# Kernel optimization log

Hardware: AMD Instinct MI355X
Metric: run time of the kernel (lower is better)

## Reference

```python
"""Hybrid decoder block: macaron SwiGLU pair around a parallel-branch token mixer.

The token mixer runs multi-head latent attention (DeepSeek-V3 style, low-rank q / kv
compression, decoupled shared rotary key) and a chunked gated DeltaNet (Qwen3-Next
style, short causal conv on q/k/v, per-head decay, gated output norm) on the same
normalised input. Both branches come from one combined input projection. Each branch
is projected to D_MODEL, the branches are merged by per-channel sigmoid gates computed
from the input, and one output projection follows. 16 learned meta tokens are
prepended and dropped at the end.

Inputs : x (BATCH, SEQ, D_MODEL) float32 plus parameters (per-layer ones stacked on a
         leading DEPTH axis).
Output : (BATCH, SEQ, D_MODEL).
"""
import math
import jax, jax.numpy as jnp
from jax import lax
import numpy as np

D_MODEL = 1024
BATCH = 4
SEQ = 4096
DEPTH = 1

N_META = 16
EPS = 1e-6
D_FF = 2816
MLA_HEADS = 8
MLA_Q_RANK = 256
MLA_KV_RANK = 128
MLA_NOPE = 64
MLA_ROPE = 32
MLA_V = 64
ROPE_THETA = 10000.0
Q_BLOCK = 128
GDN_HEADS = 8
GDN_DK = 64
GDN_DV = 64
CONV_K = 4
CHUNK = 64
SPLITS = (MLA_Q_RANK, MLA_KV_RANK, MLA_ROPE,
          GDN_HEADS * GDN_DK, GDN_HEADS * GDN_DK, GDN_HEADS * GDN_DV,
          GDN_HEADS, GDN_HEADS, GDN_HEADS * GDN_DV,
          D_MODEL, D_MODEL)
D_IN = sum(SPLITS)
GDN_CONV_CH = 2 * GDN_HEADS * GDN_DK + GDN_HEADS * GDN_DV


def rmsnorm(x, w):
    x32 = x.astype(jnp.float32)
    y = x32 * lax.rsqrt(jnp.mean(x32 * x32, axis=-1, keepdims=True) + EPS)
    return (y * w.astype(jnp.float32)).astype(x.dtype)


def swiglu(x, w_gate, w_up, w_down):
    return (jax.nn.silu(x @ w_gate) * (x @ w_up)) @ w_down


def rope_tables(length):
    pos = jnp.arange(length, dtype=jnp.float32)
    inv = ROPE_THETA ** (-jnp.arange(0, MLA_ROPE, 2, dtype=jnp.float32) / MLA_ROPE)
    ang = pos[:, None] * inv[None, :]
    return jnp.cos(ang), jnp.sin(ang)


def apply_rope(x, cos, sin):
    half = x.shape[-1] // 2
    x1 = x[..., :half].astype(jnp.float32)
    x2 = x[..., half:].astype(jnp.float32)
    out = jnp.concatenate([x1 * cos - x2 * sin, x2 * cos + x1 * sin], axis=-1)
    return out.astype(x.dtype)


def mla(c_q_raw, c_kv_raw, k_rope_raw, q_norm, w_uq, kv_norm, w_ukv):
    b, length, _ = c_q_raw.shape
    q = (rmsnorm(c_q_raw, q_norm) @ w_uq).reshape(b, length, MLA_HEADS, MLA_NOPE + MLA_ROPE)
    kv = (rmsnorm(c_kv_raw, kv_norm) @ w_ukv).reshape(b, length, MLA_HEADS, MLA_NOPE + MLA_V)
    q_nope, q_rope = q[..., :MLA_NOPE], q[..., MLA_NOPE:]
    k_nope, v = kv[..., :MLA_NOPE], kv[..., MLA_NOPE:]
    cos, sin = rope_tables(length)
    q_rope = apply_rope(q_rope, cos[:, None, :], sin[:, None, :])
    k_rope = apply_rope(k_rope_raw, cos, sin)
    scale = (MLA_NOPE + MLA_ROPE) ** -0.5
    n_blk = -(-length // Q_BLOCK)
    l_pad = n_blk * Q_BLOCK

    def to_blocks(t):
        t = jnp.pad(t, ((0, 0), (0, l_pad - length), (0, 0), (0, 0)))
        return t.reshape(b, n_blk, Q_BLOCK, MLA_HEADS, t.shape[-1]).transpose(1, 0, 2, 3, 4)

    qn_blocks = to_blocks(q_nope)
    qr_blocks = to_blocks(q_rope)
    starts = jnp.arange(n_blk, dtype=jnp.int32) * Q_BLOCK
    k_pos = jnp.arange(length, dtype=jnp.int32)

    def attend_block(args):
        qn_b, qr_b, start = args
        s = (jnp.einsum('bqhd,bkhd->bhqk', qn_b, k_nope)
             + jnp.einsum('bqhd,bkd->bhqk', qr_b, k_rope)).astype(jnp.float32) * scale
        q_pos = start + jnp.arange(Q_BLOCK, dtype=jnp.int32)
        causal = k_pos[None, :] <= q_pos[:, None]
        s = jnp.where(causal, s, -jnp.inf)
        p = jax.nn.softmax(s, axis=-1).astype(v.dtype)
        return jnp.einsum('bhqk,bkhd->bqhd', p, v)

    o = lax.map(attend_block, (qn_blocks, qr_blocks, starts))
    o = o.transpose(1, 0, 2, 3, 4).reshape(b, l_pad, MLA_HEADS * MLA_V)
    return o[:, :length]


def short_conv(x, w):
    ch = x.shape[-1]
    return lax.conv_general_dilated(
        x, w[:, None, :].astype(x.dtype), window_strides=(1,),
        padding=[(CONV_K - 1, 0)], dimension_numbers=('NWC', 'WIO', 'NWC'),
        feature_group_count=ch)


def l2norm(x):
    return x * lax.rsqrt(jnp.sum(x * x, axis=-1, keepdims=True) + EPS)


def gated_deltanet(q_raw, k_raw, v_raw, b_raw, a_raw, z_raw, conv_w, a_log, dt_bias, gdn_norm):
    b, length, _ = q_raw.shape
    dtype = q_raw.dtype
    qkv = jax.nn.silu(short_conv(jnp.concatenate([q_raw, k_raw, v_raw], axis=-1), conv_w))
    nq = GDN_HEADS * GDN_DK
    q = qkv[..., :nq].reshape(b, length, GDN_HEADS, GDN_DK).astype(jnp.float32)
    k = qkv[..., nq:2 * nq].reshape(b, length, GDN_HEADS, GDN_DK).astype(jnp.float32)
    v = qkv[..., 2 * nq:].reshape(b, length, GDN_HEADS, GDN_DV).astype(jnp.float32)
    q = l2norm(q) * (GDN_DK ** -0.5)
    k = l2norm(k)
    beta = jax.nn.sigmoid(b_raw.astype(jnp.float32))
    g = -jnp.exp(a_log.astype(jnp.float32)) * jax.nn.softplus(
        a_raw.astype(jnp.float32) + dt_bias.astype(jnp.float32))

    pad_front = (-N_META) % CHUNK
    lc = pad_front + length
    n_chunk = lc // CHUNK

    def to_chunks(t):
        t = jnp.pad(t, ((0, 0), (pad_front, 0)) + ((0, 0),) * (t.ndim - 2))
        t = t.reshape((b, n_chunk, CHUNK) + t.shape[2:])
        return jnp.moveaxis(t, 3, 1)

    qc, kc, vc = to_chunks(q), to_chunks(k), to_chunks(v)
    bc = to_chunks(beta)
    gc = jnp.cumsum(to_chunks(g), axis=-1)
    tri_incl = jnp.tril(jnp.ones((CHUNK, CHUNK), dtype=bool))
    tri_strict = jnp.tril(jnp.ones((CHUNK, CHUNK), dtype=bool), -1)
    diff = gc[..., :, None] - gc[..., None, :]
    decay = jnp.exp(jnp.where(tri_incl, diff, -jnp.inf))
    kb = kc * bc[..., None]
    lmat = jnp.where(tri_strict, jnp.einsum('bhncd,bhnsd->bhncs', kb, kc) * decay, 0.0)
    eye = jnp.eye(CHUNK, dtype=jnp.float32)
    tmat = lax.linalg.triangular_solve(eye + lmat, jnp.broadcast_to(eye, lmat.shape),
                                       left_side=True, lower=True)
    u_c = tmat @ (vc * bc[..., None])
    w_c = tmat @ (kb * jnp.exp(gc)[..., None])
    intra = jnp.einsum('bhncd,bhnsd->bhncs', qc, kc) * decay

    def step(state, inp):
        q_i, k_i, u_i, w_i, g_i, a_i = inp
        v_new = u_i - w_i @ state
        o_i = (q_i * jnp.exp(g_i)[..., None]) @ state + a_i @ v_new
        g_last = g_i[..., -1]
        k_dec = k_i * jnp.exp(g_last[..., None] - g_i)[..., None]
        state = state * jnp.exp(g_last)[..., None, None] + jnp.einsum('bhcd,bhce->bhde', k_dec, v_new)
        return state, o_i

    xs = tuple(jnp.moveaxis(t, 2, 0) for t in (qc, kc, u_c, w_c, gc, intra))
    s0 = jnp.zeros((b, GDN_HEADS, GDN_DK, GDN_DV), jnp.float32)
    _, o = lax.scan(step, s0, xs)
    o = o.transpose(1, 0, 3, 2, 4).reshape(b, lc, GDN_HEADS, GDN_DV)[:, pad_front:]
    z = z_raw.reshape(b, length, GDN_HEADS, GDN_DV).astype(jnp.float32)
    o = rmsnorm(o, gdn_norm) * jax.nn.silu(z)
    return o.reshape(b, length, GDN_HEADS * GDN_DV).astype(dtype)


def _w(k, shape, fan_in):
    return jax.random.normal(k, shape, jnp.float32) * (fan_in ** -0.5)


def _gain(k, shape):
    return 1.0 + 0.02 * jax.random.normal(k, shape, jnp.float32)


def setup_inputs(seed: int = 0) -> dict:
    key = jax.random.key(seed)
    ks = jax.random.split(key, 32)
    d = D_MODEL
    dt = jnp.exp(jax.random.uniform(ks[15], (DEPTH, GDN_HEADS), jnp.float32,
                                    minval=math.log(1e-3), maxval=math.log(1e-1)))
    return {
        'x': jax.random.normal(ks[0], (BATCH, SEQ, d), jnp.float32),
        'meta_tokens': jax.random.normal(ks[1], (N_META, d), jnp.float32),
        'ffn1_norm': _gain(ks[2], (DEPTH, d)),
        'ffn1_w_gate': _w(ks[3], (DEPTH, d, D_FF), d),
        'ffn1_w_up': _w(ks[4], (DEPTH, d, D_FF), d),
        'ffn1_w_down': _w(ks[5], (DEPTH, D_FF, d), D_FF),
        'mix_norm': _gain(ks[6], (DEPTH, d)),
        'w_in': _w(ks[7], (DEPTH, d, D_IN), d),
        'q_norm': _gain(ks[8], (DEPTH, MLA_Q_RANK)),
        'w_uq': _w(ks[9], (DEPTH, MLA_Q_RANK, MLA_HEADS * (MLA_NOPE + MLA_ROPE)), MLA_Q_RANK),
        'kv_norm': _gain(ks[10], (DEPTH, MLA_KV_RANK)),
        'w_ukv': _w(ks[11], (DEPTH, MLA_KV_RANK, MLA_HEADS * (MLA_NOPE + MLA_V)), MLA_KV_RANK),
        'w_mla_o': _w(ks[12], (DEPTH, MLA_HEADS * MLA_V, d), MLA_HEADS * MLA_V),
        'conv_w': _w(ks[13], (DEPTH, CONV_K, GDN_CONV_CH), CONV_K),
        'a_log': jnp.log(jax.random.uniform(ks[14], (DEPTH, GDN_HEADS), jnp.float32, minval=1.0, maxval=16.0)),
        'dt_bias': dt + jnp.log(-jnp.expm1(-dt)),
        'gdn_norm': _gain(ks[16], (DEPTH, GDN_DV)),
        'w_gdn_o': _w(ks[17], (DEPTH, GDN_HEADS * GDN_DV, d), GDN_HEADS * GDN_DV),
        'w_out': _w(ks[18], (DEPTH, d, d), d),
        'ffn2_norm': _gain(ks[19], (DEPTH, d)),
        'ffn2_w_gate': _w(ks[20], (DEPTH, d, D_FF), d),
        'ffn2_w_up': _w(ks[21], (DEPTH, d, D_FF), d),
        'ffn2_w_down': _w(ks[22], (DEPTH, D_FF, d), D_FF),
        'final_norm': _gain(ks[23], (d,)),
    }


def reference(x, meta_tokens, ffn1_norm, ffn1_w_gate, ffn1_w_up, ffn1_w_down, mix_norm, w_in,
              q_norm, w_uq, kv_norm, w_ukv, w_mla_o, conv_w, a_log, dt_bias, gdn_norm, w_gdn_o,
              w_out, ffn2_norm, ffn2_w_gate, ffn2_w_up, ffn2_w_down, final_norm):
    b = x.shape[0]
    meta = jnp.broadcast_to(meta_tokens[None].astype(x.dtype), (b, N_META, D_MODEL))
    h = jnp.concatenate([meta, x], axis=1)
    split_points = [int(p) for p in np.cumsum(SPLITS)[:-1]]
    for l in range(DEPTH):
        h = h + 0.5 * swiglu(rmsnorm(h, ffn1_norm[l]), ffn1_w_gate[l], ffn1_w_up[l], ffn1_w_down[l])
        u = rmsnorm(h, mix_norm[l])
        (c_q, c_kv, k_rope, g_q, g_k, g_v, g_b, g_a, g_z,
         gate_mla, gate_gdn) = jnp.split(u @ w_in[l], split_points, axis=-1)
        y_mla = mla(c_q, c_kv, k_rope, q_norm[l], w_uq[l], kv_norm[l], w_ukv[l]) @ w_mla_o[l]
        y_gdn = gated_deltanet(g_q, g_k, g_v, g_b, g_a, g_z, conv_w[l], a_log[l], dt_bias[l],
                               gdn_norm[l]) @ w_gdn_o[l]
        merged = jax.nn.sigmoid(gate_mla) * y_mla + jax.nn.sigmoid(gate_gdn) * y_gdn
        h = h + merged @ w_out[l]
        h = h + 0.5 * swiglu(rmsnorm(h, ffn2_norm[l]), ffn2_w_gate[l], ffn2_w_up[l], ffn2_w_down[l])
    return rmsnorm(h, final_norm)[:, N_META:]
```

## Files before the change

### kernel.hip

```cpp
#include <hip/hip_runtime.h>
#include <hip/hip_cooperative_groups.h>
#include <stdint.h>
#include <stdio.h>
namespace cg = cooperative_groups;

#ifndef MULTI
#define MULTI 0
#endif

#define DI __device__ __forceinline__
typedef unsigned short u16;
typedef short bf16x8 __attribute__((ext_vector_type(8)));
typedef short s16x4 __attribute__((ext_vector_type(4)));
typedef float f32x16 __attribute__((ext_vector_type(16)));
typedef __bf16 bf2_t __attribute__((ext_vector_type(2)));
typedef float f2_t __attribute__((ext_vector_type(2)));

#define MFMA(a, b, c) __builtin_amdgcn_mfma_f32_32x32x16_bf16((a), (b), (c), 0, 0, 0)
#define MFMAF(a, b, c) __builtin_amdgcn_mfma_f32_32x32x2f32((a), (b), (c), 0, 0, 0)

constexpr int NB = 4, L = 4112, T = NB * L, MP = 16640, NRT = 65, LP = 4160;
constexpr int NTHR = 512, HALF_SMEM = 74240;
constexpr int NCH = 65, NJOBS = 32 * NCH;
constexpr int NATT = 33 * 32;
// ... 89 lines not shown
}
DI bf16x8 perm_read(const u16* m, int row, int ld, int ks, int hh) {
  const u16* q = m + row * ld + 16 * ks + 4 * hh;
  uint2 lo = *(const uint2*)q;
  uint2 hi = *(const uint2*)(q + 8);
  uint4 u = {lo.x, lo.y, hi.x, hi.y};
  return __builtin_bit_cast(bf16x8, u);
}

DI float row_reduce32(float (&v)[32], int lane) {
#pragma unroll
  for (int k = 0; k < 16; ++k) { bool up = lane & 16; float send = up ? v[k] : v[k + 16]; float keep = up ? v[k + 16] : v[k]; v[k] = keep + __shfl_xor(send, 16); }
#pragma unroll
  for (int k = 0; k < 8; ++k) { bool up = lane & 8; float send = up ? v[k] : v[k + 8]; float keep = up ? v[k + 8] : v[k]; v[k] = keep + __shfl_xor(send, 8); }
#pragma unroll
  for (int k = 0; k < 4; ++k) { bool up = lane & 4; float send = up ? v[k] : v[k + 4]; float keep = up ? v[k + 4] : v[k]; v[k] = keep + __shfl_xor(send, 4); }
#pragma unroll
  for (int k = 0; k < 2; ++k) { bool up = lane & 2; float send = up ? v[k] : v[k + 2]; float keep = up ? v[k + 2] : v[k]; v[k] = keep + __shfl_xor(send, 2); }
  { bool up = lane & 1; float send = up ? v[0] : v[1]; float keep = up ? v[1] : v[0]; v[0] = keep + __shfl_xor(send, 1); }
  return v[0];
}

struct RsReq { float* rs; const float* ssq; int nslots; float invn; };
DI void rs_part(const RsReq& q, int row0) {
  const int tid = threadIdx.x;
  if (tid < 256) {
    const float* s = q.ssq + (size_t)(row0 + tid) * q.nslots;
    float a = 0.f;
    if (q.nslots == 16) {
      const float4 v0 = *(const float4*)s, v1 = *(const float4*)(s + 4), v2 = *(const float4*)(s + 8), v3 = *(const float4*)(s + 12);
      a = ((v0.x + v0.y) + (v0.z + v0.w)) + ((v1.x + v1.y) + (v1.z + v1.w)) + ((v2.x + v2.y) + (v2.z + v2.w)) + ((v3.x + v3.y) + (v3.z + v3.w));
    } else if (q.nslots == 4) {
      const float4 v0 = *(const float4*)s;
      a = (v0.x + v0.y) + (v0.z + v0.w);
    } else {
      const float2 v0 = *(const float2*)s;
      a = v0.x + v0.y;
    }
    q.rs[tid] = rsqrtf(a * q.invn + EPS);
  }
}

template <int AMODE>
DI void gemm_accum(f32x16 (&acc)[4][2], u16* lds, const P& p, const u16* A, int lda, const float* normw,
                   const u16* Bt, int ldb, int K, int row0, int col0, RsReq rq = RsReq{nullptr, nullptr, 0, 0.f}) {
  int tid = threadIdx.x;
  asm volatile("" : "+v"(tid));
  const int lane = tid & 63, w = tid >> 6, wm = w >> 2, wn = w & 3, l32 = lane & 31, hh = lane >> 5;
  int nk = K >> 6;
  asm volatile("" : "+s"(nk));
  int mvalid = (T - (row0 + wm * 128) + 31) >> 5;
  mvalid = mvalid < 0 ? 0 : (mvalid > 4 ? 4 : mvalid);
  uint4 ra0, ra1, ra2, ra3, rb0, rb1, rb2, rb3;
  float4 fa0, fa1, fa2, fa3, fa4, fa5, fa6, fa7;
  float4 nw;
  const int ldr = tid >> 3, ldkc = tid & 7;
  const char* Abase = (const char*)(A + (size_t)row0 * lda);
  const char* Bbase = (const char*)(Bt + (size_t)col0 * ldb);
  const unsigned aoff = (unsigned)(ldr * lda + ldkc * 8) * 2u, astep = (unsigned)(64 * lda) * 2u;
  const unsigned boff = (unsigned)(ldr * ldb + ldkc * 8) * 2u, bstep = (unsigned)(64 * ldb) * 2u;
  const int fr = tid >> 4, fkc = tid & 15;
#define LA_(i) (*(const uint4*)(Abase + (size_t)kt__ * 128 + (aoff + (unsigned)(i) * astep)))
#define LB_(i) (*(const uint4*)(Bbase + (size_t)kt__ * 128 + (boff + (unsigned)(i) * bstep)))
#define LF_(i) (*(const float4*)(hrow(p, (row0 + fr + 32 * (i)) < T ? (row0 + fr + 32 * (i)) : T - 1) + kt__ * 64 + fkc * 4))
#define G_LOAD(kt_)                                                                                       \
  {                                                                                                       \
    const int kt__ = (kt_);                                                                               \
    if (AMODE == 0) { ra0 = LA_(0); ra1 = LA_(1); ra2 = LA_(2); ra3 = LA_(3); }                           \
    else {                                                                                                \
      fa0 = LF_(0); fa1 = LF_(1); fa2 = LF_(2); fa3 = LF_(3); fa4 = LF_(4); fa5 = LF_(5); fa6 = LF_(6); fa7 = LF_(7); \
      nw = *(const float4*)(normw + kt__ * 64 + fkc * 4);                                                 \
    }                                                                                                     \
    rb0 = LB_(0); rb1 = LB_(1); rb2 = LB_(2); rb3 = LB_(3);                                               \
  }
#define SA_(i, v) *(uint4*)(As_ + (ldr + 64 * (i)) * LDT + ldkc * 8) = (v)
#define SB_(i, v) *(uint4*)(Bs_ + (ldr + 64 * (i)) * LDT + ldkc * 8) = (v)
#define SF_(i, f) { uint2 v_ = {pk2((f).x * nw.x, (f).y * nw.y), pk2((f).z * nw.z, (f).w * nw.w)}; *(uint2*)(As_ + (fr + 32 * (i)) * LDT + fkc * 4) = v_; }
#define S_STORE(st_)                                                                                      \
  {                                                                                                       \
    u16* As_ = lds + (st_) * STAGE;                                                                       \
    u16* Bs_ = As_ + 256 * LDT;                                                                           \
    if (AMODE == 0) { SA_(0, ra0); SA_(1, ra1); SA_(2, ra2); SA_(3, ra3); }                               \
    else { SF_(0, fa0) SF_(1, fa1) SF_(2, fa2) SF_(3, fa3) SF_(4, fa4) SF_(5, fa5) SF_(6, fa6) SF_(7, fa7) } \
    SB_(0, rb0); SB_(1, rb1); SB_(2, rb2); SB_(3, rb3);                                                   \
  }
  asm volatile("" ::: "memory");
  __builtin_amdgcn_sched_barrier(0);
  if (AMODE == 1 || row0 + 256 <= T) {
#define PIECE_STORE(i, st_)                                                                               \
  {                                                                                                       \
    u16* As_ = lds + (st_) * STAGE;                                                                       \
    u16* Bs_ = As_ + 256 * LDT;                                                                           \
    if (AMODE == 0) {                                                                                     \
      if ((i) == 0) SA_(0, ra0); if ((i) == 1) SA_(1, ra1); if ((i) == 2) SA_(2, ra2); if ((i) == 3) SA_(3, ra3); \
      if ((i) == 4) SB_(0, rb0); if ((i) == 5) SB_(1, rb1); if ((i) == 6) SB_(2, rb2); if ((i) == 7) SB_(3, rb3); \
    } else {                                                                                              \
      if ((i) == 0) { SF_(0, fa0) SB_(0, rb0); } if ((i) == 1) { SF_(1, fa1) SB_(1, rb1); }               \
      if ((i) == 2) { SF_(2, fa2) SB_(2, rb2); } if ((i) == 3) { SF_(3, fa3) SB_(3, rb3); }               \
      if ((i) == 4) SF_(4, fa4) if ((i) == 5) SF_(5, fa5) if ((i) == 6) SF_(6, fa6) if ((i) == 7) SF_(7, fa7) \
    }                                                                                                     \
  }
#define PIECE_LOAD(i, kt_)                                                                                \
  {                                                                                                       \
    const int kt__ = (kt_);                                                                               \
    if (AMODE == 0) {                                                                                     \
      if ((i) == 0) ra0 = LA_(0); if ((i) == 1) ra1 = LA_(1); if ((i) == 2) ra2 = LA_(2); if ((i) == 3) ra3 = LA_(3); \
      if ((i) == 4) rb0 = LB_(0); if ((i) == 5) rb1 = LB_(1); if ((i) == 6) rb2 = LB_(2); if ((i) == 7) rb3 = LB_(3); \
    } else {                                                                                              \
      if ((i) == 0) { fa0 = LF_(0); rb0 = LB_(0); } if ((i) == 1) { fa1 = LF_(1); rb1 = LB_(1); }         \
      if ((i) == 2) { fa2 = LF_(2); rb2 = LB_(2); } if ((i) == 3) { fa3 = LF_(3); rb3 = LB_(3); }         \
      if ((i) == 4) fa4 = LF_(4); if ((i) == 5) fa5 = LF_(5); if ((i) == 6) fa6 = LF_(6);                 \
      if ((i) == 7) { fa7 = LF_(7); nw = *(const float4*)(normw + kt__ * 64 + fkc * 4); }                 \
    }                                                                                                     \
  }
#define K_PIPE_PRO                                                                                       \
    G_LOAD(0);                                                                                            \
    if (rq.rs) rs_part(rq, row0);                                                                         \
    S_STORE(0);                                                                                           \
    G_LOAD(nk > 1 ? 1 : 0);                                                                               \
    __syncthreads();                                                                                      \
    int kt = 0;
#define K_BODY(HFN, DOLOAD)                                                                               \
    {                                                                                                     \
      const u16* As = lds + (kt & 1) * STAGE;                                                             \
      const u16* Bs = As + 256 * LDT;                                                                     \
      const u16* ap = As + (wm * 128 + l32) * LDT + hh * 8;                                               \
      const u16* bp = Bs + (wn * 64 + l32) * LDT + hh * 8;                                                \
      const int nst = (kt + 1) & 1;                                                                       \
      const int ktn = kt + 2 < nk ? kt + 2 : nk - 1;                                                      \
      bf16x8 af[2][2], bq[2][2];                                                                          \
      bq[0][0] = *(const bf16x8*)(bp);                                                                    \
      bq[0][1] = *(const bf16x8*)(bp + 32 * LDT);                                                         \
      af[0][0] = *(const bf16x8*)(ap);                                                                    \
      af[0][1] = *(const bf16x8*)(ap + 32 * LDT);                                                         \
      _Pragma("unroll") for (int sq = 0; sq < 4 * (HFN); ++sq) {                                          \
        const int st = (HFN) == 2 ? sq : 2 * sq;                                  \
        const int ks = st >> 1, hf = st & 1, cur = sq & 1, nxt = cur ^ 1;                                 \
        if (sq + 1 < 4 * (HFN)) {                                                                         \
          const int st2 = (HFN) == 2 ? sq + 1 : 2 * (sq + 1);                                             \
          const int ks2 = st2 >> 1, hf2 = st2 & 1;                                                        \
          af[nxt][0] = *(const bf16x8*)(ap + (hf2 * 2 + 0) * 32 * LDT + ks2 * 16);                        \
          af[nxt][1] = *(const bf16x8*)(ap + (hf2 * 2 + 1) * 32 * LDT + ks2 * 16);                        \
          if (hf2 == 0) {                                                                                 \
            bq[ks2 & 1][0] = *(const bf16x8*)(bp + ks2 * 16);                                             \
            bq[ks2 & 1][1] = *(const bf16x8*)(bp + 32 * LDT + ks2 * 16);                                  \
          }                                                                                               \
        }                                                                                                 \
        if ((HFN) == 2) { PIECE_STORE(sq, nst) if (DOLOAD) PIECE_LOAD(sq, ktn) }                          \
        else { PIECE_STORE(2 * sq, nst) PIECE_STORE(2 * sq + 1, nst) if (DOLOAD) { PIECE_LOAD(2 * sq, ktn) PIECE_LOAD(2 * sq + 1, ktn) } } \
        acc[hf * 2 + 0][0] = MFMA(af[cur][0], bq[ks & 1][0], acc[hf * 2 + 0][0]);                         \
        acc[hf * 2 + 0][1] = MFMA(af[cur][0], bq[ks & 1][1], acc[hf * 2 + 0][1]);                         \
        acc[hf * 2 + 1][0] = MFMA(af[cur][1], bq[ks & 1][0], acc[hf * 2 + 1][0]);                         \
        acc[hf * 2 + 1][1] = MFMA(af[cur][1], bq[ks & 1][1], acc[hf * 2 + 1][1]);                         \
        __builtin_amdgcn_sched_barrier(0);                                                                \
      }                                                                                                   \
      __syncthreads();                                                                                    \
    }
#define K_PIPE(HFN) K_PIPE_PRO for (; kt < nk - 2; ++kt) K_BODY(HFN, 1) for (; kt < nk; ++kt) K_BODY(HFN, 0)
    K_PIPE(2)
  } else {
    K_PIPE(1)
  }
#undef K_PIPE
#undef K_PIPE_PRO
#undef K_BODY
#undef PIECE_STORE
#undef PIECE_LOAD
  asm volatile("" ::: "memory");
  __builtin_amdgcn_sched_barrier(0);
#undef G_LOAD
#undef S_STORE
#undef LA_
#undef LB_
#undef LF_
#undef SA_
#undef SB_
#undef SF_
}

DI void zero_acc(f32x16 (&acc)[4][2]) {
#pragma unroll
  for (int i = 0; i < 4; ++i)
#pragma unroll
    for (int j = 0; j < 2; ++j)
#pragma unroll
      for (int r = 0; r < 16; ++r) acc[i][j][r] = 0.f;
}

#define EPI_SETUP
#define TILE_SETUP int tid_ = threadIdx.x; asm volatile("" : "+v"(tid_)); const int lane = tid_ & 63, w = tid_ >> 6, wm = w >> 2, wn = w & 3, l32 = lane & 31, hh = lane >> 5; (void)wn; (void)l32; (void)lane; (void)wm; (void)hh;
#define LROW(mt, r) (wm * 128 + (mt) * 32 + 8 * ((r) >> 2) + 4 * hh + ((r) & 3))

DI void tile_map(int it, int nct, int& rt, int& ct) {
  const int G = gridDim.x, k = it / G, b = it - k * G;
  const int per = G >> 3;
  const int o = ((G & 7) == 0 && (k + 1) * G <= 65 * nct) ? k * G + (b & 7) * per + (b >> 3) : it;
  const int nmain = 64 * nct;
  if (o >= nmain) { rt = 64; ct = o - nmain; return; }
  const int pw = 8 * 64;
  const int pnl = o / pw, w = (nct - pnl * 8) < 8 ? (nct - pnl * 8) : 8;
  const int oo = o - pnl * pw;
  rt = oo / w;
  ct = pnl * 8 + (oo - rt * w);
}

struct TrDesc { const float* src; int ldw; int K; int nvalid; int nk; int nn; u16* dst; int mode; };
DI int tr_drow(int n, int mode) {
  if (mode == 0) return n;
  return 128 * (n >> 6) + 64 * ((n & 63) >> 5) + 32 * (mode - 1) + (n & 31);
}
DI bool tr_try(int& it, const TrDesc& d, float* ts) {
  const int n = d.nk * d.nn;
  if (it >= n) { it -= n; return false; }
  const int kt = it % d.nk, nt = it / d.nk, k0 = kt * 64, n0 = nt * 64, tid = otid() & 255;
  __syncthreads();
  {
    float tv[16];
    const int nn = tid & 63, nc = n0 + nn;
#pragma unroll
    for (int i = 0; i < 16; ++i) { const int kk = i * 4 + (tid >> 6); tv[i] = nc < d.nvalid ? d.src[(size_t)(k0 + kk) * d.ldw + nc] : 0.f; }
#pragma unroll
    for (int i = 0; i < 16; ++i) { const int kk = i * 4 + (tid >> 6); ts[kk * 65 + nn] = tv[i]; }
  }
  __syncthreads();
#pragma unroll
  for (int i = 0; i < 2; ++i) {
    const int idx = tid + 256 * i, nn = idx >> 3, c = idx & 7;
    float e[8];
#pragma unroll
    for (int j = 0; j < 8; ++j) e[j] = ts[(c * 8 + j) * 65 + nn];
    uint4 o = {pk2(e[0], e[1]), pk2(e[2], e[3]), pk2(e[4], e[5]), pk2(e[6], e[7])};
    *(uint4*)(d.dst + (size_t)tr_drow(n0 + nn, d.mode) * d.K + k0 + c * 8) = o;
  }
  return true;
}

DI void phase0(const P& p, unsigned char* smem) {
  const int tid = otid(), lane = tid & 63, w = tid >> 6, half = (__builtin_amdgcn_readfirstlane(tid >> 8) & 1);
  const int bid = obid();
  float* ts = (float*)(smem + half * HALF_SMEM);
  const int NT0 = 704 * 3 + 640 + 256 * 2 + 48 + 32 + 128 * 2 + 256;
  for (int ip = bid; ip < NT0 / 2; ip += gridDim.x) {
    int it = 2 * ip + half;
    if (tr_try(it, TrDesc{p.wg1, 2816, 1024, 2816, 16, 44, WSP(u16, OFF_W1T), 1}, ts)) continue;
    if (tr_try(it, TrDesc{p.wu1, 2816, 1024, 2816, 16, 44, WSP(u16, OFF_W1T), 2}, ts)) continue;
    if (tr_try(it, TrDesc{p.wd1, 1024, 2816, 1024, 44, 16, WSP(u16, OFF_W2T), 0}, ts)) continue;
    if (tr_try(it, TrDesc{p.win, 4528, 1024, 2480, 16, 40, WSP(u16, OFF_WIN), 0}, ts)) continue;
    if (tr_try(it, TrDesc{p.win + 2480, 4528, 1024, 1024, 16, 16, WSP(u16, OFF_WGM), 0}, ts)) continue;
    if (tr_try(it, TrDesc{p.win + 3504, 4528, 1024, 1024, 16, 16, WSP(u16, OFF_WGG), 0}, ts)) continue;
    if (tr_try(it, TrDesc{p.wuq, 768, 256, 768, 4, 12, WSP(u16, OFF_WUQ), 0}, ts)) continue;
    if (tr_try(it, TrDesc{p.wukv, 1024, 128, 1024, 2, 16, WSP(u16, OFF_WUKV), 0}, ts)) continue;
    if (tr_try(it, TrDesc{p.wmo, 1024, 512, 1024, 8, 16, WSP(u16, OFF_WMO), 0}, ts)) continue;
    if (tr_try(it, TrDesc{p.wgo, 1024, 512, 1024, 8, 16, WSP(u16, OFF_WGO), 0}, ts)) continue;
    if (tr_try(it, TrDesc{p.wout, 1024, 1024, 1024, 16, 16, WSP(u16, OFF_WOUT), 0}, ts)) continue;
  }
  u16* hb = WSP(u16, OFF_HB);
  float* ssq0 = WSP(float, OFF_SSQ0);
  {
    float4 g4[4];
#pragma unroll
    for (int i = 0; i < 4; ++i) g4[i] = *(const float4*)(p.n1 + lane * 4 + 256 * i);
    for (int r0 = (bid * 8 + w) * 4; r0 < T; r0 += gridDim.x * 8 * 4) {
      float4 v[4][4];
#pragma unroll
      for (int q = 0; q < 4; ++q) {
        const float* src = xrow(p, r0 + q);
#pragma unroll
        for (int i = 0; i < 4; ++i) v[q][i] = *(const float4*)(src + lane * 4 + 256 * i);
      }
#pragma unroll
      for (int q = 0; q < 4; ++q) {
        float ss = 0.f;
#pragma unroll
        for (int i = 0; i < 4; ++i) {
          const float4 x4 = v[q][i];
          ss += x4.x * x4.x + x4.y * x4.y + x4.z * x4.z + x4.w * x4.w;
          uint2 o = {pk2(x4.x * g4[i].x, x4.y * g4[i].y), pk2(x4.z * g4[i].z, x4.w * g4[i].w)};
          *(uint2*)(hb + (size_t)(r0 + q) * 1024 + lane * 4 + 256 * i) = o;
        }
#pragma unroll
        for (int m = 32; m >= 1; m >>= 1) ss += __shfl_xor(ss, m);
        if (lane < 16) ssq0[(size_t)(r0 + q) * 16 + lane] = lane == 0 ? ss : 0.f;
      }
    }
  }
  float* cosT = WSP(float, OFF_ROPE);
  float* sinT = cosT + L * 16;
  for (int idx = bid * NTHR + tid; idx < L * 16; idx += gridDim.x * NTHR) {
    int pos = idx >> 4, i = idx & 15;
    double inv = 1.0;
    const double rr = 0.5623413251903491;
    for (int j = 0; j < i; ++j) inv *= rr;
    float ang = (float)pos * (float)inv;
    double q = (double)ang * 0.15915494309189535;
    q -= __builtin_rint(q);
    float fr = (float)q;
    ((float2*)cosT)[idx] = make_float2(__builtin_amdgcn_cosf(fr), __builtin_amdgcn_sinf(fr));
    (void)sinT;
  }
  if (bid == 0 && tid == 0) *WSP(int, OFF_CNT) = 0;
}

DI void phase_gateup(const P& p, unsigned char* smem, const u16* Wt, const float* ssq) {
  u16* lds = (u16*)smem;
  float* rs = (float*)(smem + RS_OFF);
  const u16* hb = WSP(u16, OFF_HB);
  u16* act = WSP(u16, OFF_X);
// ... 260 lines not shown
        pm = pm >= L ? pm - L : pm;
      }
    } else {
#pragma unroll
      for (int mt = 0; mt < 4; ++mt)
#pragma unroll
        for (int r = 0; r < 16; ++r) {
          const int lr = LROW(mt, r), row = row0 + lr;
          qb[(unsigned)(row * 768 + col)] = f2bf(acc[mt][nt][r] * rs[lr] * QSCALE);
          if ((r & 3) == 3) { asm volatile("" ::: "memory"); __builtin_amdgcn_sched_barrier(0); }
        }
    }
  }
}
DI void up_kv_tile(const P& p, unsigned char* smem, int tile) {
  u16* lds = (u16*)smem;
  float* rs = (float*)(smem + RS_OFF);
  const int ct = tile % 4, rt = tile / 4, row0 = rt * 256, col0 = ct * 256;
  u16* kn = WSP(u16, OFF_KN);
  u16* vt = WSP(u16, OFF_VT);
  __syncthreads();
  f32x16 acc[4][2];
  zero_acc(acc);
  gemm_accum<0>(acc, lds, p, WSP(u16, OFF_PROJA) + 256, 2048, nullptr, WSP(u16, OFF_WUKV), 128, 128, row0, col0, RsReq{rs, WSP(float, OFF_SSQKV), 2, 1.f / 128.f});
  TILE_SETUP
  const int g64 = ct * 4 + wn, head = g64 >> 1;
  if ((g64 & 1) == 0) {
#pragma unroll
    for (int nt = 0; nt < 2; ++nt)
#pragma unroll
      for (int mt = 0; mt < 4; ++mt)
#pragma unroll
        for (int r = 0; r < 16; ++r) {
          const int lr = LROW(mt, r), row = row0 + lr;
          kn[(unsigned)(row * 512 + head * 64 + nt * 32 + l32)] = f2bf(acc[mt][nt][r] * rs[lr]);
          if ((r & 3) == 3) { asm volatile("" ::: "memory"); __builtin_amdgcn_sched_barrier(0); }
        }
  } else {
    const int rbase = row0 + wm * 128 + 4 * hh;
    const int b0 = rbase / L, bnd = (b0 + 1) * L;
    u16* vbase = vt + (size_t)(head * 64 + l32) * LP;
#pragma unroll
    for (int nt = 0; nt < 2; ++nt)
#pragma unroll
      for (int mt = 0; mt < 4; ++mt)
#pragma unroll
        for (int g = 0; g < 4; ++g) {
          const int row = rbase + mt * 32 + 8 * g, lr = row - row0;
          if (row < T) {
            const int b = row >= bnd ? b0 + 1 : b0, t = row - b * L;
            const unsigned off = (unsigned)((b * 512 + nt * 32) * LP + t);
            uint2 o = {pk2(acc[mt][nt][4 * g] * rs[lr], acc[mt][nt][4 * g + 1] * rs[lr + 1]),
                       pk2(acc[mt][nt][4 * g + 2] * rs[lr + 2], acc[mt][nt][4 * g + 3] * rs[lr + 3])};
            *(uint2*)(vbase + off) = o;
          }
          asm volatile("" ::: "memory");
          __builtin_amdgcn_sched_barrier(0);
        }
  }
}

DI void gdn_prep(const P& p, unsigned char* smem, int job) {
  const int tid = threadIdx.x, lane = tid & 63, w = tid >> 6, l32 = lane & 31, hh = lane >> 5;
  const int n = job % NCH, bh = job / NCH, hd = bh & 7, b = bh >> 3;
  float* qs = (float*)smem;
  float* ks = qs + 64 * 65;
  float* vs = ks + 64 * 65;
  float* Ls = vs + 64 * 65;
  float* gcs = Ls + 4096;
  float* betas = gcs + 64;
  float* egs = betas + 64;
  const u16* projA = WSP(u16, OFF_PROJA);
  const float* ba = WSP(float, OFF_BA);
  u16* cbase = WSP(u16, OFF_Y) + (size_t)job * 20480;
  u16* uT = cbase;
  u16* wnm = cbase + 4096;
  u16* qg = cbase + 8192;
  u16* intra = cbase + 12288;
  u16* kdT = cbase + 16384;
  const int t0 = 64 * n - 48;
  __syncthreads();
  {
    const int d = tid & 63, tg = tid >> 6;
    const int tb = t0 + tg * 8;
#pragma unroll
    for (int part = 0; part < 3; ++part) {
      const int ch = part * 512 + hd * 64 + d;
      const int col = 416 + ch;
      const float w0 = p.convw[ch], w1 = p.convw[1536 + ch], w2 = p.convw[2 * 1536 + ch], w3 = p.convw[3 * 1536 + ch];
      float* dst = part == 0 ? qs : (part == 1 ? ks : vs);
      auto ld = [&](int t) __attribute__((always_inline)) -> float { const float v_ = bf2f(projA[(size_t)(b * L + (t >= 0 ? t : 0)) * 2048 + col]); return t >= 0 ? v_ : 0.f; };
      float x0 = ld(tb - 3), x1 = ld(tb - 2), x2 = ld(tb - 1);
#pragma unroll
      for (int c = 0; c < 8; ++c) {
        const int t = tb + c;
        const float x3 = ld(t);
        const float y = w0 * x0 + w1 * x1 + w2 * x2 + w3 * x3;
        dst[(tg * 8 + c) * 65 + d] = t >= 0 ? fsilu(y) : 0.f;
        x0 = x1; x1 = x2; x2 = x3;
      }
    }
  }
  if (tid < 64) {
    const int t = t0 + tid;
    float beta = 0.f, g = 0.f;
    if (t >= 0) {
      const size_t row = (size_t)(b * L + t);
      const float braw = ba[row * 16 + hd], araw = ba[row * 16 + 8 + hd];
      beta = fsigmoid(braw);
      const float xx = araw + p.dtb[hd];
      const float sp = xx > 20.f ? xx : __logf(1.f + __expf(xx));
      g = -__expf(p.alog[hd]) * sp;
    }
    float gc = g;
#pragma unroll
    for (int off = 1; off < 64; off <<= 1) { float o = __shfl_up(gc, off); if (lane >= off) gc += o; }
    gcs[tid] = gc;
    betas[tid] = beta;
    egs[tid] = __expf(gc);
  }
  __syncthreads();
  if (tid < 256) {
    const int row = tid >> 2, q4 = tid & 3;
    float sq = 0.f, sk = 0.f;
#pragma unroll
    for (int j = 0; j < 16; ++j) { float a = qs[row * 65 + q4 * 16 + j], c = ks[row * 65 + q4 * 16 + j]; sq += a * a; sk += c * c; }
    sq += __shfl_xor(sq, 1); sq += __shfl_xor(sq, 2);
    sk += __shfl_xor(sk, 1); sk += __shfl_xor(sk, 2);
    const float fq = rsqrtf(sq + EPS) * 0.125f, fk = rsqrtf(sk + EPS);
#pragma unroll
    for (int j = 0; j < 16; ++j) { qs[row * 65 + q4 * 16 + j] *= fq; ks[row * 65 + q4 * 16 + j] *= fk; }
  }
  __syncthreads();
  {
    const int prod = w >> 2, mi = (w >> 1) & 1, ni = w & 1;
    f32x16 am;
#pragma unroll
    for (int r = 0; r < 16; ++r) am[r] = 0.f;
    if (!(mi == 0 && ni == 1)) {
      const float* ar_ = (prod == 0 ? ks : qs) + (32 * mi + l32) * 65 + hh;
      const float* kc_ = ks + (32 * ni + l32) * 65 + hh;
#pragma unroll 8
      for (int s2 = 0; s2 < 32; ++s2) am = MFMAF(ar_[2 * s2], kc_[2 * s2], am);
    }
#pragma unroll
    for (int r = 0; r < 16; ++r) {
      const int i = 32 * mi + 8 * (r >> 2) + 4 * hh + (r & 3), j = 32 * ni + l32;
      const float dec = i >= j ? __expf(gcs[i] - gcs[j]) : 0.f;
      if (prod == 0) Ls[i * 64 + j] = i > j ? am[r] * betas[i] * dec : 0.f;
      else intra[i * 64 + j] = f2bf(i >= j ? am[r] * dec : 0.f);
    }
  }
  __syncthreads();
  {
    const int col = tid & 63, part = (tid >> 6) & 3;
    const float glast = gcs[63];
    if (tid < 256) {
#pragma unroll 8
      for (int ii = 0; ii < 16; ++ii) { const int i = part * 16 + ii; qg[i * 64 + col] = f2bf(qs[i * 65 + col] * egs[i]); }
    } else {
#pragma unroll
      for (int c2 = 0; c2 < 2; ++c2) {
        const int c8 = part * 2 + c2;
        float e[8];
#pragma unroll
        for (int j = 0; j < 8; ++j) { const int i = c8 * 8 + j; e[j] = ks[i * 65 + col] * __expf(glast - gcs[i]); }
        uint4 o = {pk2(e[0], e[1]), pk2(e[2], e[3]), pk2(e[4], e[5]), pk2(e[6], e[7])};
        *(uint4*)(kdT + col * 64 + c8 * 8) = o;
      }
    }
    if (tid == 128) WSP(float, OFF_DEC)[job] = expf(glast);
  }
  __syncthreads();
  {
    const int col = tid & 63;
    const bool isw = (tid & 127) >= 64;
    float* xs = isw ? ks : vs;
    float* dbuf = qs;
    if (tid < 128) {
      float X[32];
#pragma unroll
      for (int i = 0; i < 32; ++i) {
        float rhs = xs[i * 65 + col] * betas[i];
        if (isw) rhs *= egs[i];
        float a0 = rhs, a1 = 0.f, a2 = 0.f, a3 = 0.f;
        const float* lrow = Ls + i * 64;
#pragma unroll
        for (int j4 = 0; j4 < (i >> 2); ++j4) {
          const float4 l4 = *(const float4*)(lrow + 4 * j4);
          a0 -= l4.x * X[4 * j4];
          a1 -= l4.y * X[4 * j4 + 1];
          a2 -= l4.z * X[4 * j4 + 2];
          a3 -= l4.w * X[4 * j4 + 3];
        }
        if ((i & 3) >= 1) a0 -= lrow[(i & ~3)] * X[(i & ~3)];
        if ((i & 3) >= 2) a1 -= lrow[(i & ~3) + 1] * X[(i & ~3) + 1];
        if ((i & 3) >= 3) a2 -= lrow[(i & ~3) + 2] * X[(i & ~3) + 2];
        X[i] = (a0 + a1) + (a2 + a3);
        xs[i * 65 + col] = X[i];
        if ((i & 3) == 3) asm volatile("" ::: "memory");
      }
      if (!isw) {
#pragma unroll
        for (int c8 = 0; c8 < 4; ++c8) {
          uint4 o = {pk2(X[c8 * 8], X[c8 * 8 + 1]), pk2(X[c8 * 8 + 2], X[c8 * 8 + 3]), pk2(X[c8 * 8 + 4], X[c8 * 8 + 5]), pk2(X[c8 * 8 + 6], X[c8 * 8 + 7])};
          *(uint4*)(uT + col * 64 + c8 * 8) = o;
        }
      } else {
        u16* wp = wnm + col;
#pragma unroll
        for (int i = 0; i < 32; ++i) { wp[i * 64] = f2bf(-X[i]); if ((i & 7) == 7) asm volatile("" ::: "memory"); }
      }
    }
    __syncthreads();
    {
      const int c = tid & 127, rg = tid >> 7;
      const float* xq = (c < 64 ? vs : ks) + (c & 63);
      float d[8];
#pragma unroll
      for (int e = 0; e < 8; ++e) d[e] = 0.f;
#pragma unroll
      for (int j4 = 0; j4 < 8; ++j4) {
        const float x0 = xq[(4 * j4) * 65], x1 = xq[(4 * j4 + 1) * 65], x2 = xq[(4 * j4 + 2) * 65], x3 = xq[(4 * j4 + 3) * 65];
#pragma unroll
        for (int e = 0; e < 8; ++e) {
          const float4 l4 = *(const float4*)(Ls + (32 + 8 * rg + e) * 64 + 4 * j4);
          d[e] += l4.x * x0 + l4.y * x1 + l4.z * x2 + l4.w * x3;
        }
      }
#pragma unroll
      for (int e = 0; e < 8; ++e) dbuf[(8 * rg + e) * 128 + c] = d[e];
    }
    __syncthreads();
    if (tid < 128) {
      float X[32];
#pragma unroll
      for (int ii = 0; ii < 32; ++ii) {
        const int i = 32 + ii;
        float rhs = xs[i * 65 + col] * betas[i];
        if (isw) rhs *= egs[i];
        float a0 = rhs - dbuf[ii * 128 + tid], a1 = 0.f, a2 = 0.f, a3 = 0.f;
        const float* lrow = Ls + i * 64 + 32;
#pragma unroll
        for (int j4 = 0; j4 < (ii >> 2); ++j4) {
          const float4 l4 = *(const float4*)(lrow + 4 * j4);
          a0 -= l4.x * X[4 * j4];
          a1 -= l4.y * X[4 * j4 + 1];
          a2 -= l4.z * X[4 * j4 + 2];
          a3 -= l4.w * X[4 * j4 + 3];
        }
        if ((ii & 3) >= 1) a0 -= lrow[(ii & ~3)] * X[(ii & ~3)];
        if ((ii & 3) >= 2) a1 -= lrow[(ii & ~3) + 1] * X[(ii & ~3) + 1];
        if ((ii & 3) >= 3) a2 -= lrow[(ii & ~3) + 2] * X[(ii & ~3) + 2];
        X[ii] = (a0 + a1) + (a2 + a3);
        if ((ii & 3) == 3) asm volatile("" ::: "memory");
      }
      if (!isw) {
#pragma unroll
        for (int c8 = 0; c8 < 4; ++c8) {
          uint4 o = {pk2(X[c8 * 8], X[c8 * 8 + 1]), pk2(X[c8 * 8 + 2], X[c8 * 8 + 3]), pk2(X[c8 * 8 + 4], X[c8 * 8 + 5]), pk2(X[c8 * 8 + 6], X[c8 * 8 + 7])};
          *(uint4*)(uT + col * 64 + 32 + c8 * 8) = o;
        }
      } else {
        u16* wp = wnm + col + 32 * 64;
#pragma unroll
        for (int i = 0; i < 32; ++i) { wp[i * 64] = f2bf(-X[i]); if ((i & 7) == 7) asm volatile("" ::: "memory"); }
      }
    }
  }
}

DI void phase4(const P& p, unsigned char* smem) {
  int item = blockIdx.x;
  for (; item < NJOBS; item += gridDim.x) gdn_prep(p, smem, item);
  for (; item < NJOBS + NRT * 3; item += gridDim.x) up_q_tile(p, smem, item - NJOBS);
  for (; item < NJOBS + NRT * 7; item += gridDim.x) up_kv_tile(p, smem, item - NJOBS - NRT * 3);
  u16* vt = WSP(u16, OFF_VT);
  for (int idx = blockIdx.x * NTHR + threadIdx.x; idx < NB * 8 * 64 * 48; idx += gridDim.x * NTHR) {
    const int rowi = idx / 48, c = idx - rowi * 48;
    vt[(size_t)rowi * LP + L + c] = 0;
  }
}

DI void gdn_scan(const P& p, unsigned char* smem, int bh) {
  const int tid = threadIdx.x & 255, lane = tid & 63, w = tid >> 6, l32 = lane & 31, hh = lane >> 5;
  const int hd = bh & 7, b = bh >> 3;
  u16* ops = (u16*)smem;
  float* os = (float*)(smem + 5 * 64 * 68 * 2);
  const u16* gbase = WSP(u16, OFF_Y) + (size_t)bh * NCH * 20480;
  const float* decs = WSP(float, OFF_DEC) + bh * NCH;
  const u16* projZ = WSP(u16, OFF_PROJZ);
  u16* ogdn = WSP(u16, OFF_OGDN);
  f32x16 S[2];
#pragma unroll
  for (int r = 0; r < 16; ++r) { S[0][r] = 0.f; S[1][r] = 0.f; }
  uint4 st[10];
  auto gload = [&](int n) __attribute__((always_inline)) {
    const u16* src = gbase + (size_t)n * 20480;
#pragma unroll
    for (int i = 0; i < 10; ++i) st[i] = *(const uint4*)(src + (size_t)(tid + 256 * i) * 8);
  };
  auto sstore = [&]() __attribute__((always_inline)) {
#pragma unroll
    for (int i = 0; i < 10; ++i) {
      const int c = tid + 256 * i;
      u16* d = ops + (c >> 3) * 68 + (c & 7) * 8;
      *(uint2*)d = make_uint2(st[i].x, st[i].y);
      *(uint2*)(d + 4) = make_uint2(st[i].z, st[i].w);
    }
  };
  __syncthreads();
  gload(0);
  sstore();
  __syncthreads();
  for (int n = 0; n < NCH; ++n) {
    const float dS = decs[n];
    uint4 z0 = make_uint4(0u, 0u, 0u, 0u), z1 = z0;
    {
      const int i_ = tid >> 2, q4_ = tid & 3, t_ = 64 * n - 48 + i_;
      if (t_ >= 0) { const u16* zp_ = projZ + (size_t)(b * L + t_) * 512 + hd * 64 + q4_ * 16; z0 = *(const uint4*)zp_; z1 = *(const uint4*)(zp_ + 8); }
    }
    if (n + 1 < NCH) gload(n + 1);
    if (w < 2) {
      const int nh = w;
      const u16* uT = ops;
      const u16* wnm = ops + 64 * 68;
      const u16* qg = ops + 2 * 64 * 68;
      const u16* intra = ops + 3 * 64 * 68;
      const u16* kdT = ops + 4 * 64 * 68;
      bf16x8 Sb[4];
#pragma unroll
      for (int ks = 0; ks < 4; ++ks) Sb[ks] = pack8(S[ks >> 1], ks & 1);
      f32x16 vn[2];
#pragma unroll
      for (int mt = 0; mt < 2; ++mt)
#pragma unroll
        for (int g = 0; g < 4; ++g) {
          const uint2 uu = *(const uint2*)(uT + (32 * nh + l32) * 68 + 32 * mt + 8 * g + 4 * hh);
          vn[mt][4 * g + 0] = __uint_as_float(uu.x << 16);
          vn[mt][4 * g + 1] = __uint_as_float(uu.x & 0xffff0000u);
          vn[mt][4 * g + 2] = __uint_as_float(uu.y << 16);
          vn[mt][4 * g + 3] = __uint_as_float(uu.y & 0xffff0000u);
        }
#pragma unroll
      for (int mt = 0; mt < 2; ++mt)
#pragma unroll
        for (int ks = 0; ks < 4; ++ks) vn[mt] = MFMA(perm_read(wnm, 32 * mt + l32, 68, ks, hh), Sb[ks], vn[mt]);
      bf16x8 vb[4];
#pragma unroll
      for (int ks = 0; ks < 4; ++ks) vb[ks] = pack8(vn[ks >> 1], ks & 1);
      f32x16 oa[2];
#pragma unroll
      for (int r = 0; r < 16; ++r) { oa[0][r] = 0.f; oa[1][r] = 0.f; }
#pragma unroll
      for (int mt = 0; mt < 2; ++mt)
#pragma unroll
        for (int ks = 0; ks < 4; ++ks) {
          oa[mt] = MFMA(perm_read(qg, 32 * mt + l32, 68, ks, hh), Sb[ks], oa[mt]);
          oa[mt] = MFMA(perm_read(intra, 32 * mt + l32, 68, ks, hh), vb[ks], oa[mt]);
        }
#pragma unroll
      for (int mt = 0; mt < 2; ++mt) {
#pragma unroll
        for (int r = 0; r < 16; ++r) S[mt][r] *= dS;
#pragma unroll
        for (int ks = 0; ks < 4; ++ks) S[mt] = MFMA(perm_read(kdT, 32 * mt + l32, 68, ks, hh), vb[ks], S[mt]);
      }
#pragma unroll
      for (int mt = 0; mt < 2; ++mt)
#pragma unroll
        for (int r = 0; r < 16; ++r) os[(32 * mt + 8 * (r >> 2) + 4 * hh + (r & 3)) * 65 + 32 * nh + l32] = oa[mt][r];
    }
    __syncthreads();
    {
      const int i = tid >> 2, q4 = tid & 3;
      const int t = 64 * n - 48 + i;
      float ov[16];
      float ss = 0.f;
#pragma unroll
      for (int j = 0; j < 16; ++j) { ov[j] = os[i * 65 + q4 * 16 + j]; ss += ov[j] * ov[j]; }
      ss += __shfl_xor(ss, 1);
      ss += __shfl_xor(ss, 2);
      const float rstd = rsqrtf(ss * (1.f / 64.f) + EPS);
      if (t >= 0) {
        const size_t grow = (size_t)(b * L + t);
        const float* gw = p.gdnn + q4 * 16;
#define GZ(zw, j) pk2(ov[2 * (j)] * rstd * gw[2 * (j)] * fsilu(__uint_as_float((zw) << 16)), ov[2 * (j) + 1] * rstd * gw[2 * (j) + 1] * fsilu(__uint_as_float((zw) & 0xffff0000u)))
        const uint4 o0 = make_uint4(GZ(z0.x, 0), GZ(z0.y, 1), GZ(z0.z, 2), GZ(z0.w, 3));
        const uint4 o1 = make_uint4(GZ(z1.x, 4), GZ(z1.y, 5), GZ(z1.z, 6), GZ(z1.w, 7));
#undef GZ
        u16* op = ogdn + grow * 512 + hd * 64 + q4 * 16;
        *(uint4*)op = o0;
        *(uint4*)(op + 8) = o1;
      }
    }
    if (n + 1 < NCH) sstore();
    __syncthreads();
  }
}

constexpr int KLD = 104, VLD = 68;
constexpr int ATT_STAGE = 64 * KLD + 64 * VLD;
DI void attn_item(const P& p, unsigned char* smem, int qi, int bh) {
  const int tid = threadIdx.x & 255, lane = tid & 63, w = tid >> 6, l32 = lane & 31, hh = lane >> 5;
  const int b = bh >> 3, hd = bh & 7;
  const int q0 = qi == 0 ? 0 : 16 + 128 * (qi - 1);
  const int nrows = qi == 0 ? 16 : 128;
  const int ntile = (q0 + nrows - 1) / 64 + 1;
  u16* lds = (u16*)smem;
  const u16* qb = WSP(u16, OFF_Q);
  const u16* kn = WSP(u16, OFF_KN);
  const u16* kr = WSP(u16, OFF_KR);
  const u16* vt = WSP(u16, OFF_VT) + (size_t)(b * 8 + hd) * 64 * LP;
  const int qlocal = 32 * w + l32;
  const int qpos = q0 + qlocal;
  const int qposc = qpos < L ? qpos : L - 1;
  const int qmin_w = q0 + 32 * w, qmax_w = q0 + 32 * w + 31;
  bf16x8 Qf[6];
  {
    const u16* qp = qb + (size_t)(b * L + qposc) * 768 + hd * 96 + 8 * hh;
// ... 395 lines not shown
```

Before: 1.793 ms.

## Overlap GDN triangular solve with q/k gating and relax GEMM sched barriers

```diff
diff --git a/kernel.hip b/kernel.hip
--- a/kernel.hip
+++ b/kernel.hip
@@ -265,7 +265,7 @@
         acc[hf * 2 + 0][1] = MFMA(af[cur][0], bq[ks & 1][1], acc[hf * 2 + 0][1]);                         \
         acc[hf * 2 + 1][0] = MFMA(af[cur][1], bq[ks & 1][0], acc[hf * 2 + 1][0]);                         \
         acc[hf * 2 + 1][1] = MFMA(af[cur][1], bq[ks & 1][1], acc[hf * 2 + 1][1]);                         \
-        __builtin_amdgcn_sched_barrier(0);                                                                \
+        if ((sq & 1) == 1) __builtin_amdgcn_sched_barrier(0);               \
       }                                                                                                   \
       __syncthreads();                                                                                    \
     }
@@ -832,16 +832,16 @@
     }
   }
   __syncthreads();
-  {
-    const int col = tid & 63, part = (tid >> 6) & 3;
+  if (tid >= 128 && tid < 384) {
+    const int col = tid & 63, part = (tid >> 6) - 2;
     const float glast = gcs[63];
-    if (tid < 256) {
+    if (part < 2) {
 #pragma unroll 8
-      for (int ii = 0; ii < 16; ++ii) { const int i = part * 16 + ii; qg[i * 64 + col] = f2bf(qs[i * 65 + col] * egs[i]); }
+      for (int ii = 0; ii < 32; ++ii) { const int i = part * 32 + ii; qg[i * 64 + col] = f2bf(qs[i * 65 + col] * egs[i]); }
     } else {
 #pragma unroll
-      for (int c2 = 0; c2 < 2; ++c2) {
-        const int c8 = part * 2 + c2;
+      for (int c4 = 0; c4 < 4; ++c4) {
+        const int c8 = (part - 2) * 4 + c4;
         float e[8];
 #pragma unroll
         for (int j = 0; j < 8; ++j) { const int i = c8 * 8 + j; e[j] = ks[i * 65 + col] * __expf(glast - gcs[i]); }
@@ -851,101 +851,44 @@
     }
     if (tid == 128) WSP(float, OFF_DEC)[job] = expf(glast);
   }
-  __syncthreads();
-  {
+  if (tid < 128) {
     const int col = tid & 63;
-    const bool isw = (tid & 127) >= 64;
+    const bool isw = tid >= 64;
     float* xs = isw ? ks : vs;
-    float* dbuf = qs;
-    if (tid < 128) {
-      float X[32];
-#pragma unroll
-      for (int i = 0; i < 32; ++i) {
-        float rhs = xs[i * 65 + col] * betas[i];
-        if (isw) rhs *= egs[i];
-        float a0 = rhs, a1 = 0.f, a2 = 0.f, a3 = 0.f;
-        const float* lrow = Ls + i * 64;
-#pragma unroll
-        for (int j4 = 0; j4 < (i >> 2); ++j4) {
-          const float4 l4 = *(const float4*)(lrow + 4 * j4);
-          a0 -= l4.x * X[4 * j4];
-          a1 -= l4.y * X[4 * j4 + 1];
-          a2 -= l4.z * X[4 * j4 + 2];
-          a3 -= l4.w * X[4 * j4 + 3];
-        }
-        if ((i & 3) >= 1) a0 -= lrow[(i & ~3)] * X[(i & ~3)];
-        if ((i & 3) >= 2) a1 -= lrow[(i & ~3) + 1] * X[(i & ~3) + 1];
-        if ((i & 3) >= 3) a2 -= lrow[(i & ~3) + 2] * X[(i & ~3) + 2];
-        X[i] = (a0 + a1) + (a2 + a3);
-        xs[i * 65 + col] = X[i];
-        if ((i & 3) == 3) asm volatile("" ::: "memory");
-      }
-      if (!isw) {
-#pragma unroll
-        for (int c8 = 0; c8 < 4; ++c8) {
-          uint4 o = {pk2(X[c8 * 8], X[c8 * 8 + 1]), pk2(X[c8 * 8 + 2], X[c8 * 8 + 3]), pk2(X[c8 * 8 + 4], X[c8 * 8 + 5]), pk2(X[c8 * 8 + 6], X[c8 * 8 + 7])};
-          *(uint4*)(uT + col * 64 + c8 * 8) = o;
-        }
-      } else {
-        u16* wp = wnm + col;
-#pragma unroll
-        for (int i = 0; i < 32; ++i) { wp[i * 64] = f2bf(-X[i]); if ((i & 7) == 7) asm volatile("" ::: "memory"); }
-      }
-    }
-    __syncthreads();
-    {
-      const int c = tid & 127, rg = tid >> 7;
-      const float* xq = (c < 64 ? vs : ks) + (c & 63);
-      float d[8];
-#pragma unroll
-      for (int e = 0; e < 8; ++e) d[e] = 0.f;
-#pragma unroll
-      for (int j4 = 0; j4 < 8; ++j4) {
-        const float x0 = xq[(4 * j4) * 65], x1 = xq[(4 * j4 + 1) * 65], x2 = xq[(4 * j4 + 2) * 65], x3 = xq[(4 * j4 + 3) * 65];
-#pragma unroll
-        for (int e = 0; e < 8; ++e) {
-          const float4 l4 = *(const float4*)(Ls + (32 + 8 * rg + e) * 64 + 4 * j4);
-          d[e] += l4.x * x0 + l4.y * x1 + l4.z * x2 + l4.w * x3;
-        }
-      }
-#pragma unroll
-      for (int e = 0; e < 8; ++e) dbuf[(8 * rg + e) * 128 + c] = d[e];
-    }
-    __syncthreads();
-    if (tid < 128) {
-      float X[32];
-#pragma unroll
-      for (int ii = 0; ii < 32; ++ii) {
-        const int i = 32 + ii;
-        float rhs = xs[i * 65 + col] * betas[i];
-        if (isw) rhs *= egs[i];
-        float a0 = rhs - dbuf[ii * 128 + tid], a1 = 0.f, a2 = 0.f, a3 = 0.f;
-        const float* lrow = Ls + i * 64 + 32;
-#pragma unroll
-        for (int j4 = 0; j4 < (ii >> 2); ++j4) {
-          const float4 l4 = *(const float4*)(lrow + 4 * j4);
-          a0 -= l4.x * X[4 * j4];
-          a1 -= l4.y * X[4 * j4 + 1];
-          a2 -= l4.z * X[4 * j4 + 2];
-          a3 -= l4.w * X[4 * j4 + 3];
-        }
-        if ((ii & 3) >= 1) a0 -= lrow[(ii & ~3)] * X[(ii & ~3)];
-        if ((ii & 3) >= 2) a1 -= lrow[(ii & ~3) + 1] * X[(ii & ~3) + 1];
-        if ((ii & 3) >= 3) a2 -= lrow[(ii & ~3) + 2] * X[(ii & ~3) + 2];
-        X[ii] = (a0 + a1) + (a2 + a3);
-        if ((ii & 3) == 3) asm volatile("" ::: "memory");
-      }
-      if (!isw) {
-#pragma unroll
-        for (int c8 = 0; c8 < 4; ++c8) {
-          uint4 o = {pk2(X[c8 * 8], X[c8 * 8 + 1]), pk2(X[c8 * 8 + 2], X[c8 * 8 + 3]), pk2(X[c8 * 8 + 4], X[c8 * 8 + 5]), pk2(X[c8 * 8 + 6], X[c8 * 8 + 7])};
-          *(uint4*)(uT + col * 64 + 32 + c8 * 8) = o;
-        }
-      } else {
-        u16* wp = wnm + col + 32 * 64;
-#pragma unroll
-        for (int i = 0; i < 32; ++i) { wp[i * 64] = f2bf(-X[i]); if ((i & 7) == 7) asm volatile("" ::: "memory"); }
-      }
+    float X[64];
+#pragma unroll
+    for (int i = 0; i < 64; ++i) {
+      float rhs = xs[i * 65 + col] * betas[i];
+      if (isw) rhs *= egs[i];
+      float a0 = rhs, a1 = 0.f, a2 = 0.f, a3 = 0.f;
+      const float* lrow = Ls + i * 64;
+#pragma unroll
+      for (int j4 = 0; j4 < (i >> 2); ++j4) {
+        const float4 l4 = *(const float4*)(lrow + 4 * j4);
+        a0 -= l4.x * X[4 * j4];
+        a1 -= l4.y * X[4 * j4 + 1];
+        a2 -= l4.z * X[4 * j4 + 2];
+        a3 -= l4.w * X[4 * j4 + 3];
+      }
+      if ((i & 3) >= 1) a0 -= lrow[(i & ~3)] * X[(i & ~3)];
+      if ((i & 3) >= 2) a1 -= lrow[(i & ~3) + 1] * X[(i & ~3) + 1];
+      if ((i & 3) >= 3) a2 -= lrow[(i & ~3) + 2] * X[(i & ~3) + 2];
+      X[i] = (a0 + a1) + (a2 + a3);
+      if ((i & 3) == 3) asm volatile("" ::: "memory");
+    }
+    if (!isw) {
+#pragma unroll
+      for (int c8 = 0; c8 < 8; ++c8) {
+        float e[8];
+#pragma unroll
+        for (int j = 0; j < 8; ++j) e[j] = X[c8 * 8 + j];
+        uint4 o = {pk2(e[0], e[1]), pk2(e[2], e[3]), pk2(e[4], e[5]), pk2(e[6], e[7])};
+        *(uint4*)(uT + col * 64 + c8 * 8) = o;
+      }
+    } else {
+      u16* wp = wnm + col;
+#pragma unroll
+      for (int i = 0; i < 64; ++i) { wp[i * 64] = f2bf(-X[i]); if ((i & 7) == 7) asm volatile("" ::: "memory"); }
     }
   }
 }
```

Result: no change. 1.784 ms (-0.5%).
